# Optimization experiments

Measured on AMD Instinct MI355X. Metric: run time of the kernel, lower is better.

Reference implementation:

```python
"""Two-layer conditioned hybrid decoder trunk (causal).

Layer 0 (even): adaLN-modulated pre-RMSNorm -> one combined input projection whose
columns are split between an RG-LRU recurrent group (Griffin) and a stick-breaking
attention group -> concatenation of both group outputs -> one output projection ->
gated residual; then adaLN-modulated conv-gated MLP.
Layer 1 (odd): adaLN-modulated pre-RMSNorm -> sliding-window (128) grouped-query
attention with learned per-head sinks and QK-norm -> gated residual; then the
conv-gated MLP.

Inputs:  x (BATCH, SEQ, D_MODEL) float32, c (BATCH, D_MODEL) float32, parameters.
Output:  (BATCH, SEQ, D_MODEL).
"""
import jax, jax.numpy as jnp
from jax import lax
import numpy as np

D_MODEL = 1024
BATCH = 16
SEQ = 2048
DEPTH = 2

HEAD_DIM = 64
EPS = 1e-6
LRU_WIDTH = D_MODEL // 2
LRU_BLOCKS = 8
LRU_BLOCK = LRU_WIDTH // LRU_BLOCKS
LRU_CONV = 4
LRU_C = 8.0
SB_HEADS = 8
SB_WIDTH = SB_HEADS * HEAD_DIM
Q_BLOCK = 128
N_EVEN_SPLITS = 5
SWA_HEADS = D_MODEL // HEAD_DIM
SWA_KV_HEADS = 4
SWA_GROUP = SWA_HEADS // SWA_KV_HEADS
WINDOW = 128
D_FF = 2816
FFN_CONV = 3
N_EVEN = (DEPTH + 1) // 2
N_ODD = DEPTH // 2


def rms_norm(x, g):
    xf = x.astype(jnp.float32)
    y = xf * lax.rsqrt(jnp.mean(xf * xf, axis=-1, keepdims=True) + EPS)
    return (y * g.astype(jnp.float32)).astype(x.dtype)


def causal_dwconv(x, w, b):
    k_width, ch = w.shape
    y = lax.conv_general_dilated(
        x, w[:, None, :].astype(x.dtype), window_strides=(1,),
        padding=[(k_width - 1, 0)], dimension_numbers=("NWC", "WIO", "NWC"),
        feature_group_count=ch)
    return y + b.astype(x.dtype)


def adaln_params(c, w, b):
    m = jax.nn.silu(c) @ w + b
    return [t[:, None, :] for t in jnp.split(m, 6, axis=-1)]


def rg_lru(x, wa, ba, wx, bx, lam):
    bsz, seq, width = x.shape
    xb = x.reshape(bsz, seq, LRU_BLOCKS, LRU_BLOCK)
    r = jax.nn.sigmoid((jnp.einsum("bsnk,nkj->bsnj", xb, wa).reshape(bsz, seq, width) + ba).astype(jnp.float32))
    i = jax.nn.sigmoid((jnp.einsum("bsnk,nkj->bsnj", xb, wx).reshape(bsz, seq, width) + bx).astype(jnp.float32))
    log_a = -LRU_C * r * jax.nn.softplus(-lam.astype(jnp.float32))
    a = jnp.exp(log_a)
    u = jnp.sqrt(-jnp.expm1(2.0 * log_a)) * (i * x.astype(jnp.float32))

    def combine(e1, e2):
        a1, b1 = e1
        a2, b2 = e2
        return a1 * a2, a2 * b1 + b2

    _, h = lax.associative_scan(combine, (a, u), axis=1)
    return h.astype(x.dtype)


def stick_breaking(q, k, v):
    bsz, seq, heads, dh = q.shape
    nb = seq // Q_BLOCK
    scale = 1.0 / np.sqrt(dh)
    qb = q.reshape(bsz, nb, Q_BLOCK, heads, dh).transpose(1, 0, 3, 2, 4)
    kh = k.transpose(0, 2, 1, 3)
    vh = v.transpose(0, 2, 1, 3)
    kpos = jnp.arange(seq)

    def block(args):
        qi, blk = args
        z = jnp.einsum("bhqd,bhkd->bhqk", qi, kh).astype(jnp.float32) * scale
        qpos = blk * Q_BLOCK + jnp.arange(Q_BLOCK)
        mask = kpos[None, :] < qpos[:, None]
        sp = jnp.where(mask, jax.nn.softplus(z), 0.0)
        rev = lax.cumsum(sp, axis=3, reverse=True)
        w = jnp.exp(jnp.where(mask, z - rev, -jnp.inf))
        return jnp.einsum("bhqk,bhkd->bhqd", w.astype(v.dtype), vh)

    out = lax.map(block, (qb, jnp.arange(nb)))
    return out.transpose(1, 0, 3, 2, 4).reshape(bsz, seq, heads * dh)


def swa_sinks(q, k, v, sinks):
    bsz, seq, _, dh = q.shape
    nb = seq // WINDOW
    scale = 1.0 / np.sqrt(dh)
    qb = q.reshape(bsz, nb, WINDOW, SWA_KV_HEADS, SWA_GROUP, dh)

    def banded(t):
        tb = t.reshape(bsz, nb, WINDOW, SWA_KV_HEADS, dh)
        prev = jnp.concatenate([jnp.zeros_like(tb[:, :1]), tb[:, :-1]], axis=1)
        return jnp.concatenate([prev, tb], axis=2)

    kk, vv = banded(k), banded(v)
    s = jnp.einsum("bnqkgd,bnjkd->bnkgqj", qb, kk).astype(jnp.float32) * scale
    i = jnp.arange(WINDOW)[:, None]
    j = jnp.arange(2 * WINDOW)[None, :]
    band = (j > i) & (j <= i + WINDOW)
    blk = jnp.arange(nb)[:, None, None]
    mask = band[None] & ((j >= WINDOW)[None] | (blk > 0))
    s = jnp.where(mask[None, :, None, None], s, -jnp.inf)
    sink = sinks.astype(jnp.float32).reshape(SWA_KV_HEADS, SWA_GROUP)[None, None, :, :, None, None]
    m = jnp.maximum(jnp.max(s, axis=-1, keepdims=True), sink)
    p = jnp.exp(s - m)
    p = p / (jnp.sum(p, axis=-1, keepdims=True) + jnp.exp(sink - m))
    out = jnp.einsum("bnkgqj,bnjkd->bnqkgd", p.astype(v.dtype), vv)
    return out.reshape(bsz, seq, SWA_HEADS * dh)


def conv_ffn(h, w_gate, w_up, conv_w, conv_b, w_down):
    a = causal_dwconv(h @ w_gate, conv_w, conv_b)
    return (jax.nn.silu(a) * (h @ w_up)) @ w_down


def setup_inputs(seed: int = 0) -> dict:
    key = jax.random.key(seed)
    ks = iter(jax.random.split(key, 40))

    def nrm(shape, scale):
        return jax.random.normal(next(ks), shape, jnp.float32) * scale

    d = D_MODEL
    u = jax.random.uniform(next(ks), (N_EVEN, LRU_WIDTH), jnp.float32, minval=0.9, maxval=0.999)
    a0 = u ** (1.0 / LRU_C)
    lam = jnp.log(a0) - jnp.log1p(-a0)
    return {
        "x": nrm((BATCH, SEQ, d), 1.0),
        "c": nrm((BATCH, d), 1.0),
        "ada_w": nrm((DEPTH, d, 6 * d), 0.5 * d ** -0.5),
        "ada_b": nrm((DEPTH, 6 * d), 0.02),
        "norm_mix_g": 1.0 + nrm((DEPTH, d), 0.02),
        "norm_ffn_g": 1.0 + nrm((DEPTH, d), 0.02),
        "ev_w_in": nrm((N_EVEN, d, N_EVEN_SPLITS * LRU_WIDTH), d ** -0.5),
        "ev_conv_w": nrm((N_EVEN, LRU_CONV, LRU_WIDTH), LRU_CONV ** -0.5),
        "ev_conv_b": nrm((N_EVEN, LRU_WIDTH), 0.02),
        "ev_wa": nrm((N_EVEN, LRU_BLOCKS, LRU_BLOCK, LRU_BLOCK), LRU_BLOCK ** -0.5),
        "ev_ba": nrm((N_EVEN, LRU_WIDTH), 0.02),
        "ev_wx": nrm((N_EVEN, LRU_BLOCKS, LRU_BLOCK, LRU_BLOCK), LRU_BLOCK ** -0.5),
        "ev_bx": nrm((N_EVEN, LRU_WIDTH), 0.02),
        "ev_lam": lam,
        "ev_qn_g": 1.0 + nrm((N_EVEN, HEAD_DIM), 0.02),
        "ev_kn_g": 1.0 + nrm((N_EVEN, HEAD_DIM), 0.02),
        "ev_w_out": nrm((N_EVEN, LRU_WIDTH + SB_WIDTH, d), (LRU_WIDTH + SB_WIDTH) ** -0.5),
        "od_w_in": nrm((N_ODD, d, (SWA_HEADS + 2 * SWA_KV_HEADS) * HEAD_DIM), d ** -0.5),
        "od_qn_g": 1.0 + nrm((N_ODD, HEAD_DIM), 0.02),
        "od_kn_g": 1.0 + nrm((N_ODD, HEAD_DIM), 0.02),
        "od_sinks": nrm((N_ODD, SWA_HEADS), 1.0),
        "od_w_out": nrm((N_ODD, SWA_HEADS * HEAD_DIM, d), (SWA_HEADS * HEAD_DIM) ** -0.5),
        "ffn_w_gate": nrm((DEPTH, d, D_FF), d ** -0.5),
        "ffn_w_up": nrm((DEPTH, d, D_FF), d ** -0.5),
        "ffn_conv_w": nrm((DEPTH, FFN_CONV, D_FF), FFN_CONV ** -0.5),
        "ffn_conv_b": nrm((DEPTH, D_FF), 0.02),
        "ffn_w_down": nrm((DEPTH, D_FF, d), D_FF ** -0.5),
    }


def reference(x, c, ada_w, ada_b, norm_mix_g, norm_ffn_g,
              ev_w_in, ev_conv_w, ev_conv_b, ev_wa, ev_ba, ev_wx, ev_bx, ev_lam,
              ev_qn_g, ev_kn_g, ev_w_out,
              od_w_in, od_qn_g, od_kn_g, od_sinks, od_w_out,
              ffn_w_gate, ffn_w_up, ffn_conv_w, ffn_conv_b, ffn_w_down):
    bsz, seq, _ = x.shape
    for layer in range(DEPTH):
        sh1, sc1, g1, sh2, sc2, g2 = adaln_params(c, ada_w[layer], ada_b[layer])
        h = rms_norm(x, norm_mix_g[layer]) * (1.0 + sc1) + sh1
        if layer % 2 == 0:
            e = layer // 2
            xr, gr, q, k, v = jnp.split(h @ ev_w_in[e], N_EVEN_SPLITS, axis=-1)
            xr = causal_dwconv(xr, ev_conv_w[e], ev_conv_b[e])
            hr = rg_lru(xr, ev_wa[e], ev_ba[e], ev_wx[e], ev_bx[e], ev_lam[e])
            ya = hr * jax.nn.gelu(gr)
            q = rms_norm(q.reshape(bsz, seq, SB_HEADS, HEAD_DIM), ev_qn_g[e])
            k = rms_norm(k.reshape(bsz, seq, SB_HEADS, HEAD_DIM), ev_kn_g[e])
            v = v.reshape(bsz, seq, SB_HEADS, HEAD_DIM)
            yb = stick_breaking(q, k, v)
            mix = jnp.concatenate([ya, yb], axis=-1) @ ev_w_out[e]
        else:
            o = layer // 2
            p = h @ od_w_in[o]
            q_w = SWA_HEADS * HEAD_DIM
            kv_w = SWA_KV_HEADS * HEAD_DIM
            q = rms_norm(p[..., :q_w].reshape(bsz, seq, SWA_HEADS, HEAD_DIM), od_qn_g[o])
            k = rms_norm(p[..., q_w:q_w + kv_w].reshape(bsz, seq, SWA_KV_HEADS, HEAD_DIM), od_kn_g[o])
            v = p[..., q_w + kv_w:].reshape(bsz, seq, SWA_KV_HEADS, HEAD_DIM)
            mix = swa_sinks(q, k, v, od_sinks[o]) @ od_w_out[o]
        x = x + g1 * mix
        h = rms_norm(x, norm_ffn_g[layer]) * (1.0 + sc2) + sh2
        x = x + g2 * conv_ffn(h, ffn_w_gate[layer], ffn_w_up[layer], ffn_conv_w[layer],
                              ffn_conv_b[layer], ffn_w_down[layer])
    return x
```

## Files before the change

kernel.hip:

```cpp
#include <hip/hip_runtime.h>
#include <hip/hip_cooperative_groups.h>
#include <cstdio>
#include <cstdint>
namespace cg = cooperative_groups;

#define LAS __attribute__((address_space(3)))
typedef unsigned short bf16_t;
typedef short bf16x8 __attribute__((ext_vector_type(8)));
typedef short s16x4 __attribute__((ext_vector_type(4)));
typedef float f32x4 __attribute__((ext_vector_type(4)));
typedef float f32x2 __attribute__((ext_vector_type(2)));
typedef float f32x16 __attribute__((ext_vector_type(16)));
typedef unsigned u32x4 __attribute__((ext_vector_type(4)));
typedef unsigned u32x2 __attribute__((ext_vector_type(2)));
typedef __bf16 bf2_t __attribute__((ext_vector_type(2)));

__device__ __forceinline__ unsigned pk2(float lo, float hi) { f32x2 v = {lo, hi}; bf2_t r = __builtin_convertvector(v, bf2_t); return __builtin_bit_cast(unsigned, r); }
__device__ __forceinline__ float bflo(unsigned u) { return __uint_as_float(u << 16); }
__device__ __forceinline__ float bfhi(unsigned u) { return __uint_as_float(u & 0xffff0000u); }
#define LDS_WAIT() asm volatile("s_waitcnt lgkmcnt(0)" ::: "memory")
__device__ __forceinline__ float sx(float v, int mask, int lane) { return __int_as_float(__builtin_amdgcn_ds_bpermute((lane ^ mask) << 2, __float_as_int(v))); }

constexpr int NB = 16, SEQ = 2048, DM = 1024, M = NB * SEQ, FF = 2816;
constexpr float EPS = 1e-6f;
// ... 363 lines not shown
    const bf16_t* kg = K + (rowbase + srow) * 512 + h * 64 + spc * 8;
    const bf16_t* vg = V + (rowbase + srow) * 512 + h * 64 + spc * 8;
    LAS unsigned* flags = (LAS unsigned*)(lds + SB_FLAG);
    __syncthreads();
    u32x4 kreg = *(const u32x4*)(kg + (size_t)(nkt - 1) * 64 * 512), vreg = *(const u32x4*)(vg + (size_t)(nkt - 1) * 64 * 512);
    *(LAS u32x4*)(lds + srow * KSTR + spc * 16) = kreg; *(LAS u32x4*)(lds + SB_VOFF + srow * VSTR + spc * 16) = vreg;
    __syncthreads();
    int cur = 0;
    const int q4 = (lane & 15) >> 2, p4 = lane & 3, blk = (lane >> 4) & 1;
    const int vlane_off = (4 * hh + q4) * VSTR + 8 * (4 * blk + p4);
    for (int kt = nkt - 1; kt >= 0; --kt) {
        if (kt > 0) { kreg = *(const u32x4*)(kg + (size_t)(kt - 1) * 64 * 512); vreg = *(const u32x4*)(vg + (size_t)(kt - 1) * 64 * 512); }
        const LAS unsigned char* kb_ = lds + cur * KBUF; const LAS unsigned char* vb_ = lds + SB_VOFF + cur * VBUF;
        bool wdone = __all(carry >= 160.0f);
        if (!wdone) {
#pragma unroll
            for (int kb = 1; kb >= 0; --kb) {
                const int kb32 = 2 * kt + kb;
                if (kb32 <= qblk) {
                    const bool diag = (kb32 == qblk);
                    f32x16 z;
#pragma unroll
                    for (int i = 0; i < 16; ++i) z[i] = 0.f;
#pragma unroll
                    for (int s = 0; s < 4; ++s) { const bf16x8 a = *(const LAS bf16x8*)(kb_ + (32 * kb + r) * KSTR + 32 * s + 16 * hh); z = MFMA32(a, qf[s], z); }
                    float sp[16];
#pragma unroll
                    for (int i = 0; i < 16; ++i) {
                        const float e = __builtin_amdgcn_exp2f(z[i]);
                        float v = __builtin_amdgcn_logf(1.0f + e);
                        if (diag && !(crow(i, hh) < r)) v = 0.f;
                        sp[i] = v;
                    }
                    float G[4], Gp[4];
#pragma unroll
                    for (int g = 0; g < 4; ++g) { G[g] = (sp[4 * g] + sp[4 * g + 1]) + (sp[4 * g + 2] + sp[4 * g + 3]); Gp[g] = sx(G[g], 32, lane); }
                    float suf = carry; float w[16];
#pragma unroll
                    for (int g = 3; g >= 0; --g) {
                        float run = suf + (hh == 0 ? Gp[g] : 0.f);
#pragma unroll
                        for (int i = 4 * g + 3; i >= 4 * g; --i) {
                            run += sp[i];
                            float wv = __builtin_amdgcn_exp2f(z[i] - run);
                            if (diag && !(crow(i, hh) < r)) wv = 0.f;
                            w[i] = wv;
                        }
                        suf += G[g] + Gp[g];
                    }
                    carry = suf;
#pragma unroll
                    for (int s = 0; s < 2; ++s) {
                        const bf16x8 pf = pack8(w[8 * s], w[8 * s + 1], w[8 * s + 2], w[8 * s + 3], w[8 * s + 4], w[8 * s + 5], w[8 * s + 6], w[8 * s + 7]);
                        const LAS unsigned char* vp = vb_ + (32 * kb + 16 * s) * VSTR + vlane_off;
                        const bf16x8 a0 = tr8(vp, 8 * VSTR), a1 = tr8(vp + 64, 8 * VSTR);
                        O0 = MFMA32(a0, pf, O0); O1 = MFMA32(a1, pf, O1);
                    }
                }
            }
            wdone = __all(carry >= 160.0f);
        }
        if (kt > 0) { *(LAS u32x4*)(lds + (cur ^ 1) * KBUF + srow * KSTR + spc * 16) = kreg; *(LAS u32x4*)(lds + SB_VOFF + (cur ^ 1) * VBUF + srow * VSTR + spc * 16) = vreg; }
        if (lane == 0) flags[(kt & 1) * 8 + wid] = wdone ? 1u : 0u;
        __syncthreads();
        unsigned alld = 1u;
#pragma unroll
        for (int w8 = 0; w8 < 8; ++w8) alld &= flags[(kt & 1) * 8 + w8];
        if (alld) break;
        cur ^= 1;
    }
    bf16_t* yp = Y + (rowbase + qw0 + r) * 1024 + 512 + h * 64 + 4 * hh;
#pragma unroll
    for (int g = 0; g < 4; ++g) {
        u32x2 w0; w0.x = pk2(O0[4 * g], O0[4 * g + 1]); w0.y = pk2(O0[4 * g + 2], O0[4 * g + 3]); *(u32x2*)(yp + 8 * g) = w0;
        u32x2 w1; w1.x = pk2(O1[4 * g], O1[4 * g + 1]); w1.y = pk2(O1[4 * g + 2], O1[4 * g + 3]); *(u32x2*)(yp + 32 + 8 * g) = w1;
    }
}

constexpr int SW_VOFF = 192 * KSTR;
__device__ __forceinline__ void swa_unit(LAS unsigned char* lds, const bf16_t* Q, const bf16_t* K, const bf16_t* V, const float* sinks, bf16_t* Y, int b, int kvh, int qc, int tid, int wid, int lane) {
    const int r = lane & 31, hh = lane >> 5;
    const int head = 4 * kvh + (wid >> 1), qsub = wid & 1;
    const int qw0 = 64 * qc + 32 * qsub;
    const size_t rowbase = (size_t)b * SEQ;
    const int kbase = 64 * qc - 128;
    __syncthreads();
#pragma unroll
    for (int it = 0; it < 3; ++it) {
        const int idx = tid + it * 512, srow = idx >> 3, spc = idx & 7, kpos = kbase + srow;
        u32x4 kv = (u32x4){0u, 0u, 0u, 0u}, vv = (u32x4){0u, 0u, 0u, 0u};
        if (kpos >= 0) { kv = *(const u32x4*)(K + (rowbase + kpos) * 256 + kvh * 64 + spc * 8); vv = *(const u32x4*)(V + (rowbase + kpos) * 256 + kvh * 64 + spc * 8); }
        *(LAS u32x4*)(lds + srow * KSTR + spc * 16) = kv; *(LAS u32x4*)(lds + SW_VOFF + srow * VSTR + spc * 16) = vv;
    }
    bf16x8 qf[4];
    { const bf16_t* qp = Q + (rowbase + qw0 + r) * 1024 + head * 64 + 8 * hh;
#pragma unroll
      for (int s = 0; s < 4; ++s) qf[s] = *(const bf16x8*)(qp + 16 * s); }
    __syncthreads();
    f32x16 O0, O1;
#pragma unroll
    for (int i = 0; i < 16; ++i) { O0[i] = 0.f; O1[i] = 0.f; }
    float mrun = sinks[head] * LOG2E, lsum = (hh == 0) ? 1.0f : 0.0f;
    const int q4 = (lane & 15) >> 2, p4 = lane & 3, blk = (lane >> 4) & 1;
    const int vlane_off = (4 * hh + q4) * VSTR + 8 * (4 * blk + p4);
#pragma unroll
    for (int j = 0; j < 5; ++j) {
        const int rb = qsub + j;
        const int key0 = kbase + 32 * rb;
        if (key0 >= 0) {
            f32x16 z;
#pragma unroll
            for (int i = 0; i < 16; ++i) z[i] = 0.f;
#pragma unroll
            for (int s = 0; s < 4; ++s) { const bf16x8 a = *(const LAS bf16x8*)(lds + (32 * rb + r) * KSTR + 32 * s + 16 * hh); z = MFMA32(a, qf[s], z); }
            float bm = -3.0e38f;
#pragma unroll
            for (int i = 0; i < 16; ++i) {
                bool valid = true;
                if (j == 0) valid = (crow(i, hh) > r);
                if (j == 4) valid = (crow(i, hh) <= r);
                if (!valid) z[i] = -3.0e38f;
                bm = fmaxf(bm, z[i]);
            }
            bm = fmaxf(bm, sx(bm, 32, lane));
            const float mnew = fmaxf(mrun, bm);
            const float alpha = __builtin_amdgcn_exp2f(mrun - mnew);
            mrun = mnew;
            float w[16]; float ps = 0.f;
#pragma unroll
            for (int i = 0; i < 16; ++i) { w[i] = __builtin_amdgcn_exp2f(z[i] - mnew); ps += w[i]; }
            lsum = lsum * alpha + ps;
#pragma unroll
            for (int i = 0; i < 16; ++i) { O0[i] *= alpha; O1[i] *= alpha; }
#pragma unroll
            for (int s = 0; s < 2; ++s) {
                const bf16x8 pf = pack8(w[8 * s], w[8 * s + 1], w[8 * s + 2], w[8 * s + 3], w[8 * s + 4], w[8 * s + 5], w[8 * s + 6], w[8 * s + 7]);
                const LAS unsigned char* vp = lds + SW_VOFF + (32 * rb + 16 * s) * VSTR + vlane_off;
                const bf16x8 a0 = tr8(vp, 8 * VSTR), a1 = tr8(vp + 64, 8 * VSTR);
                O0 = MFMA32(a0, pf, O0); O1 = MFMA32(a1, pf, O1);
            }
        }
    }
    lsum += sx(lsum, 32, lane);
    const float inv = 1.0f / lsum;
    bf16_t* yp = Y + (rowbase + qw0 + r) * 1024 + head * 64 + 4 * hh;
#pragma unroll
    for (int g = 0; g < 4; ++g) {
        u32x2 w0; w0.x = pk2(O0[4 * g] * inv, O0[4 * g + 1] * inv); w0.y = pk2(O0[4 * g + 2] * inv, O0[4 * g + 3] * inv); *(u32x2*)(yp + 8 * g) = w0;
        u32x2 w1; w1.x = pk2(O1[4 * g] * inv, O1[4 * g + 1] * inv); w1.y = pk2(O1[4 * g + 2] * inv, O1[4 * g + 3] * inv); *(u32x2*)(yp + 32 + 8 * g) = w1;
    }
}

constexpr int XCS = 68;
struct LruArgs { const bf16_t* XR; const bf16_t* GR; bf16_t* Y; const float* convw; const float* convb; const float* wa; const float* ba; const float* wx; const float* bx; const float* lam; };
__device__ __forceinline__ void lru_item(LAS unsigned char* lds, const LruArgs& A, int item, int tid, int wid, int lane) {
    const int b = item >> 4, n = (item >> 1) & 7, half = item & 1;
    const int r = lane & 31, hh = lane >> 5;
    const int co = lane & 7, tsub = lane >> 3;
    const size_t rowbase = (size_t)b * SEQ;
    LAS float* xcw = (LAS float*)(lds + wid * (32 * XCS * 4));
    LAS float* exch = (LAS float*)(lds + 8 * (32 * XCS * 4));
    float cw[4][8], cbv[8];
#pragma unroll
    for (int k = 0; k < 4; ++k)
#pragma unroll
        for (int j = 0; j < 8; ++j) cw[k][j] = A.convw[k * 512 + 64 * n + 8 * co + j];
#pragma unroll
    for (int j = 0; j < 8; ++j) cbv[j] = A.convb[64 * n + 8 * co + j];
    bf16x8 waf[4], wxf[4];
#pragma unroll
    for (int s = 0; s < 4; ++s) {
        float ta[8], tx[8];
#pragma unroll
        for (int j = 0; j < 8; ++j) { const int idx = (n * 64 + 16 * s + 8 * hh + j) * 64 + 32 * half + r; ta[j] = A.wa[idx]; tx[j] = A.wx[idx]; }
        waf[s] = pack8(ta[0], ta[1], ta[2], ta[3], ta[4], ta[5], ta[6], ta[7]);
        wxf[s] = pack8(tx[0], tx[1], tx[2], tx[3], tx[4], tx[5], tx[6], tx[7]);
    }
    const int c = 64 * n + 32 * half + r;
    const float ba_c = A.ba[c], bx_c = A.bx[c];
    const float lam_c = A.lam[c];
    const float spl2 = 8.0f * (fmaxf(-lam_c, 0.f) + log1pf(expf(-fabsf(lam_c)))) * LOG2E;
    __syncthreads();
    float hin = 0.f;
    for (int pass = 0; pass < 2; ++pass) {
        float hstate = hin, Aw = 1.0f;
        for (int blk = 0; blk < 8; ++blk) {
            const int tb = 256 * wid + 32 * blk;
#pragma unroll
            for (int p = 0; p < 4; ++p) {
                const int tl = 8 * p + tsub, t = tb + tl;
                float av[8];
#pragma unroll
                for (int j = 0; j < 8; ++j) av[j] = cbv[j];
#pragma unroll
                for (int k = 0; k < 4; ++k) {
                    const int tt = t - 3 + k;
                    if (tt >= 0) {
                        const u32x4 raw = *(const u32x4*)(A.XR + (rowbase + tt) * 512 + 64 * n + 8 * co);
                        av[0] += cw[k][0] * bflo(raw.x); av[1] += cw[k][1] * bfhi(raw.x); av[2] += cw[k][2] * bflo(raw.y); av[3] += cw[k][3] * bfhi(raw.y);
                        av[4] += cw[k][4] * bflo(raw.z); av[5] += cw[k][5] * bfhi(raw.z); av[6] += cw[k][6] * bflo(raw.w); av[7] += cw[k][7] * bfhi(raw.w);
                    }
                }
                *(LAS f32x4*)(xcw + tl * XCS + 8 * co) = (f32x4){av[0], av[1], av[2], av[3]};
                *(LAS f32x4*)(xcw + tl * XCS + 8 * co + 4) = (f32x4){av[4], av[5], av[6], av[7]};
            }
            LDS_WAIT();
            f32x16 R, I;
#pragma unroll
            for (int i = 0; i < 16; ++i) { R[i] = 0.f; I[i] = 0.f; }
#pragma unroll
            for (int s = 0; s < 4; ++s) {
                const f32x4 a0 = *(const LAS f32x4*)(xcw + r * XCS + 16 * s + 8 * hh), a1 = *(const LAS f32x4*)(xcw + r * XCS + 16 * s + 8 * hh + 4);
                const bf16x8 af = pack8(a0[0], a0[1], a0[2], a0[3], a1[0], a1[1], a1[2], a1[3]);
                R = MFMA32(af, waf[s], R); I = MFMA32(af, wxf[s], I);
            }
            float av_[16], uv_[16];
#pragma unroll
            for (int i = 0; i < 16; ++i) {
                const float xcf = xcw[crow(i, hh) * XCS + 32 * half + r];
                const float rr = __builtin_amdgcn_rcpf(1.0f + __builtin_amdgcn_exp2f(-(R[i] + ba_c) * LOG2E));
                const float ii = __builtin_amdgcn_rcpf(1.0f + __builtin_amdgcn_exp2f(-(I[i] + bx_c) * LOG2E));
                const float la2 = -rr * spl2;
                const float a = __builtin_amdgcn_exp2f(la2);
                const float y = la2 * (2.0f / LOG2E);
                const float om = (y > -0.25f) ? -y * (1.0f + y * (0.5f + y * ((1.0f / 6.0f) + y * ((1.0f / 24.0f) + y * (1.0f / 120.0f))))) : 1.0f - a * a;
                av_[i] = a; uv_[i] = sqrtf(om) * ii * xcf;
            }
            asm volatile("" ::: "memory");
            float Ag[4], Bg[4], pA[4], pB[4];
#pragma unroll
            for (int g = 0; g < 4; ++g) {
                Ag[g] = (av_[4 * g] * av_[4 * g + 1]) * (av_[4 * g + 2] * av_[4 * g + 3]);
                Bg[g] = ((uv_[4 * g] * av_[4 * g + 1] + uv_[4 * g + 1]) * av_[4 * g + 2] + uv_[4 * g + 2]) * av_[4 * g + 3] + uv_[4 * g + 3];
                pA[g] = sx(Ag[g], 32, lane); pB[g] = sx(Bg[g], 32, lane);
            }
            float hcur = hstate, start[4];
#pragma unroll
            for (int g = 0; g < 4; ++g) {
                const float A0 = hh == 0 ? Ag[g] : pA[g], B0 = hh == 0 ? Bg[g] : pB[g];
                const float A1 = hh == 0 ? pA[g] : Ag[g], B1 = hh == 0 ? pB[g] : Bg[g];
                const float s0 = hcur; hcur = A0 * hcur + B0;
                const float s1 = hcur; hcur = A1 * hcur + B1;
                start[g] = hh == 0 ? s0 : s1; Aw *= A0 * A1;
            }
            if (pass == 1) {
#pragma unroll
                for (int g = 0; g < 4; ++g) {
                    float hv = start[g];
#pragma unroll
                    for (int i = 4 * g; i < 4 * g + 4; ++i) {
                        hv = av_[i] * hv + uv_[i];
                        const size_t row = rowbase + tb + crow(i, hh);
                        const float gv = bflo((unsigned)A.GR[row * 512 + c]);
                        const float yy = 0.7978845608028654f * (gv + 0.044715f * gv * gv * gv);
                        const float ge = gv * __builtin_amdgcn_rcpf(1.0f + __builtin_amdgcn_exp2f(-2.0f * LOG2E * yy));
                        A.Y[row * 1024 + c] = (bf16_t)(pk2(hv * ge, 0.f) & 0xffffu);
                    }
                }
            }
            hstate = hcur;
        }
        if (pass == 0) {
            if (hh == 0) { exch[(wid * 32 + r) * 2] = Aw; exch[(wid * 32 + r) * 2 + 1] = hstate; }
            __syncthreads();
            hin = 0.f;
            for (int w8 = 0; w8 < wid; ++w8) hin = exch[(w8 * 32 + r) * 2] * hin + exch[(w8 * 32 + r) * 2 + 1];
        }
    }
}

__device__ __forceinline__ float wave_sum(float v, int lane) {
#pragma unroll
    for (int o = 1; o < 64; o <<= 1) v += sx(v, o, lane);
    return v;
}
__device__ __forceinline__ int headperm(int n) { return (n & ~255) | (((n >> 5) & 1) << 7) | (((n >> 6) & 3) << 5) | (n & 31); }
__device__ __forceinline__ void transpose_item(const float* W, int N, bf16_t* WT, int K, int dst_row0, int k0, int n0, LAS float* scr, int lane) {
    float tv[32];
#pragma unroll
    for (int i = 0; i < 32; ++i) { const int kk = 2 * i + (lane >> 5); tv[i] = W[(size_t)(k0 + kk) * N + n0 + (lane & 31)]; }
#pragma unroll
    for (int i = 0; i < 32; ++i) { const int kk = 2 * i + (lane >> 5); scr[kk * 33 + (lane & 31)] = tv[i]; }
    LDS_WAIT();
    const int c8 = lane & 7;
#pragma unroll
    for (int j = 0; j < 4; ++j) { const int n = (lane >> 3) + 8 * j; const LAS float* s = scr + (8 * c8) * 33 + n;
        u32x4 o; o.x = pk2(s[0 * 33], s[1 * 33]); o.y = pk2(s[2 * 33], s[3 * 33]); o.z = pk2(s[4 * 33], s[5 * 33]); o.w = pk2(s[6 * 33], s[7 * 33]);
        *(u32x4*)(WT + (size_t)(dst_row0 + n) * K + k0 + 8 * c8) = o; }
    LDS_WAIT();
}


#define XB_TMO      128
#define XB_XCNT(j)  (256  + 64 * (j))
#define XB_XSUB(j)  (1280 + 64 * (j))
#define XB_XGEN(j)  (2304 + 64 * (j))
#define XB_TOP      3328
#define XB_TOPGEN   3392
#define XCD_BAR_WORDS 3456
#define XB_SPIN_CAP (1u << 20)
__device__ __forceinline__ unsigned xb_ld(unsigned* p)              { return __hip_atomic_load(p, __ATOMIC_RELAXED, __HIP_MEMORY_SCOPE_AGENT); }
__device__ __forceinline__ unsigned xb_add(unsigned* p, unsigned v) { return __hip_atomic_fetch_add(p, v, __ATOMIC_RELAXED, __HIP_MEMORY_SCOPE_AGENT); }
__device__ __forceinline__ unsigned xb_xcc_id() { return (unsigned)__builtin_amdgcn_s_getreg((3 << 11) | 20) & 0xFu; }
#define XB_SPIN(cond, bar) do { unsigned _sp = 0; while (cond) { __builtin_amdgcn_s_sleep(1); \
    if ((++_sp & 255u) == 0u) { if (xb_ld(&(bar)[XB_TMO])) break; if (_sp > XB_SPIN_CAP) { atomicAdd(&(bar)[XB_TMO], 1u); break; } } } } while (0)
struct XcdBarrier { unsigned* bar; unsigned x; volatile LAS unsigned* st; };
__device__ __forceinline__ void xcd_barrier_complete(unsigned* bar, unsigned x, unsigned& nloc, unsigned& nx) {
    const unsigned G = gridDim.x * gridDim.y * gridDim.z;
    unsigned sum, cnt, mine, sp = 0u;
    for (;;) {
        sum = 0u; cnt = 0u; mine = 0u;
#pragma unroll
        for (unsigned j = 0; j < 16; ++j) { const unsigned c = xb_ld(&bar[XB_XCNT(j)]); sum += c; cnt += (c > 0u) ? 1u : 0u; mine = (j == x) ? c : mine; }
        if (sum == G) break;
        __builtin_amdgcn_s_sleep(1);
        if ((++sp & 255u) == 0u) { if (xb_ld(&bar[XB_TMO])) break; if (sp > XB_SPIN_CAP) { atomicAdd(&bar[XB_TMO], 1u); break; } }
    }
    nloc = mine > 0u ? mine : 1u; nx = cnt > 0u ? cnt : 1u;
}
__device__ __forceinline__ void xcd_barrier(const XcdBarrier& b, const bool leader) {
    asm volatile("s_waitcnt vmcnt(0)" ::: "memory");
    __syncthreads();
    if (leader) {
        unsigned* bar = b.bar;
        __builtin_amdgcn_s_waitcnt(0);
        unsigned nloc = b.st[0], nx = b.st[1];
        if (nloc == 0u) { xcd_barrier_complete(bar, b.x, nloc, nx); b.st[0] = nloc; b.st[1] = nx; }
        const unsigned old = xb_add(&bar[XB_XSUB(b.x)], 1u);
        const unsigned gen = old / nloc;
        if (old + 1u == (gen + 1u) * nloc) {
            __builtin_amdgcn_fence(__ATOMIC_RELEASE, "agent");
            asm volatile("s_waitcnt vmcnt(0)" ::: "memory");
            const unsigned og = xb_add(&bar[XB_TOP], 1u);
            const unsigned tg = og / nx;
            if (og + 1u == (tg + 1u) * nx) xb_add(&bar[XB_TOPGEN], 1u);
            else XB_SPIN(xb_ld(&bar[XB_TOPGEN]) == tg, bar);
            __builtin_amdgcn_fence(__ATOMIC_ACQUIRE, "agent");
            xb_add(&bar[XB_XGEN(b.x)], 1u);
            asm volatile("s_waitcnt vmcnt(0)" ::: "memory");
        } else {
            XB_SPIN(xb_ld(&bar[XB_XGEN(b.x)]) == gen, bar);
            __builtin_amdgcn_fence(__ATOMIC_ACQUIRE, "agent");
            asm volatile("s_waitcnt vmcnt(0)" ::: "memory");
        }
    }
    __syncthreads();
}

struct Args { const float* in[27]; float* out; unsigned char* ws; };

__global__ void __launch_bounds__(512, 2) fwd_mega(Args args) {
    extern __shared__ __attribute__((aligned(16))) unsigned char lds_raw[];
    LAS unsigned char* lds = (LAS unsigned char*)lds_raw;
    cg::grid_group grid = cg::this_grid();
#define GSYNC_CG() do { if (args.ws == nullptr) grid.sync(); GSYNC(); } while (0)
#define GSYNC() do { int l_; asm volatile("v_mbcnt_lo_u32_b32 %0, -1, 0\n\tv_mbcnt_hi_u32_b32 %0, -1, %0" : "=v"(l_)); xcd_barrier(xbar, wid_s == 0 && l_ == 0); if (DUP_MASK & 4) xcd_barrier(xbar, wid_s == 0 && l_ == 0); } while (0)
    const int G = gridDim.x, bid = blockIdx.x, NGW = G * 8;
    const int wid_s = __builtin_amdgcn_readfirstlane((int)threadIdx.x >> 6);
    XcdBarrier xbar;
    {
        volatile LAS unsigned* st = (volatile LAS unsigned*)(lds + 139264);
        if (threadIdx.x < 4) st[threadIdx.x] = 0u;
        __syncthreads();
        xbar.bar = (unsigned*)(args.ws + WS_BAR); xbar.x = xb_xcc_id(); xbar.st = st;
        if (threadIdx.x == 0) (void)xb_add(&xbar.bar[XB_XCNT(xbar.x)], 1u);
    }
#define PHASE_IDS int lane_; asm volatile("v_mbcnt_lo_u32_b32 %0, -1, 0\n\tv_mbcnt_hi_u32_b32 %0, -1, %0" : "=v"(lane_)); const int lane = lane_ & 63; const int wid = wid_s; const int tid = wid * 64 + lane; const int gw = bid * 8 + wid; (void)gw;
    unsigned char* ws = args.ws;
    const float* x = args.in[0]; const float* cc = args.in[1]; const float* ada_w = args.in[2]; const float* ada_b = args.in[3];
    const float* norm_mix_g = args.in[4]; const float* norm_ffn_g = args.in[5];
    float* MOD = (float*)(ws + WS_MOD); float* SHW = (float*)(ws + WS_SHW);
    float* SSQ0 = (float*)(ws + WS_SSQ0); float* SSQ1 = (float*)(ws + WS_SSQ1); float* SSQ2 = (float*)(ws + WS_SSQ2); float* SSQ3 = (float*)(ws + WS_SSQ3);
    bf16_t* XG = (bf16_t*)(ws + WS_XG); bf16_t* PB = (bf16_t*)(ws + WS_P); bf16_t* YB = (bf16_t*)(ws + WS_Y); bf16_t* ACT = (bf16_t*)(ws + WS_ACT); bf16_t* XS = (bf16_t*)(ws + WS_XS);
    float* HALO = (float*)(ws + WS_HALO); float* FIXP = (float*)(ws + WS_FIXP); float* FIXU = (float*)(ws + WS_FIXU);
    bf16_t* W_IN0 = (bf16_t*)(ws + WS_W_IN0); bf16_t* W_OUT0 = (bf16_t*)(ws + WS_W_OUT0); bf16_t* W_GU0 = (bf16_t*)(ws + WS_W_GU0); bf16_t* W_DN0 = (bf16_t*)(ws + WS_W_DN0);
    bf16_t* W_IN1 = (bf16_t*)(ws + WS_W_IN1); bf16_t* W_OUT1 = (bf16_t*)(ws + WS_W_OUT1); bf16_t* W_GU1 = (bf16_t*)(ws + WS_W_GU1); bf16_t* W_DN1 = (bf16_t*)(ws + WS_W_DN1);

    for (int prep = 0; prep < ((DUP_MASK & 8) ? 2 : 1); ++prep) {
    for (int item = bid; item < 256; item += G) {
        PHASE_IDS
        const int l = item >> 7, chunk = item & 127;
        LAS float* sl = (LAS float*)lds;
        LAS float* part = (LAS float*)(lds + 65536);
        __syncthreads();
        for (int idx = tid; idx < 16384; idx += 512) { const float v = cc[idx]; sl[idx] = v / (1.0f + __expf(-v)); }
        __syncthreads();
        float acc[16];
#pragma unroll
        for (int bb = 0; bb < 16; ++bb) acc[bb] = 0.f;
        const int colc = chunk * 48 + (lane < 48 ? lane : 47);
        const float* Wp = ada_w + (size_t)l * 1024 * 6144 + colc;
        for (int k = 128 * wid; k < 128 * wid + 128; k += 16) {
            float wv[16];
#pragma unroll
            for (int j = 0; j < 16; ++j) wv[j] = Wp[(size_t)(k + j) * 6144];
#pragma unroll
            for (int j4 = 0; j4 < 4; ++j4)
#pragma unroll
                for (int bb = 0; bb < 16; ++bb) { const f32x4 s4 = *(const LAS f32x4*)(sl + bb * 1024 + k + 4 * j4); acc[bb] += (s4[0] * wv[4 * j4] + s4[1] * wv[4 * j4 + 1]) + (s4[2] * wv[4 * j4 + 2] + s4[3] * wv[4 * j4 + 3]); }
        }
#pragma unroll
        for (int bb = 0; bb < 16; ++bb) part[(wid * 16 + bb) * 64 + lane] = acc[bb];
        __syncthreads();
        for (int o = tid; o < 1024; o += 512) {
            const int bb = o >> 6, cl = o & 63;
            if (cl < 48) {
                float sacc = ada_b[l * 6144 + chunk * 48 + cl];
#pragma unroll
                for (int w8 = 0; w8 < 8; ++w8) sacc += part[(w8 * 16 + bb) * 64 + cl];
                MOD[((size_t)l * 16 + bb) * 6144 + chunk * 48 + cl] = sacc;
            }
        }
        __syncthreads();
    }
    {
        PHASE_IDS
        LAS float* scr = (LAS float*)(lds + wid * 16384);
        constexpr int NITEMS = 1280 + 512 + 3 * 1408 + 768 + 512 + 3 * 1408;
        for (int it = gw; it < NITEMS; it += NGW) {
            int rI = it; const float* W; int N, K; bf16_t* WT; int mapk;
            if (rI < 1280) { W = args.in[6]; N = 2560; K = 1024; WT = W_IN0; mapk = 1; }
// ... 228 lines not shown
```

Before: 2.104 ms.

## Restructure RG-LRU scan into chunked single-pass with prefetched LDS staging

The recurrent LRU item now walks the sequence in eight 256-step chunks shared by all waves instead of each wave owning a 256-step span and doing two passes. Raw inputs and gate values for the next chunk are prefetched into registers while the current chunk is processed from LDS, and a carry is passed between chunks through a per-chunk cross-wave exchange. This removes the duplicated conv/MFMA/gate work of the old two-pass scheme and the scattered global reads. Conv and projection weights are moved from registers into LDS to relieve register pressure. The cost is two block-wide barriers per chunk and a larger LDS footprint.

```diff
diff --git a/kernel.hip b/kernel.hip
--- a/kernel.hip
+++ b/kernel.hip
@@ -539,121 +539,138 @@
 }
 
 constexpr int XCS = 68;
+constexpr int LR_RAWSTR = 144, LR_GR = 37376, LR_XCW = 53760, LR_EXCH = 123392, LR_CW = 125440  , LR_WF = 126720  ;
 struct LruArgs { const bf16_t* XR; const bf16_t* GR; bf16_t* Y; const float* convw; const float* convb; const float* wa; const float* ba; const float* wx; const float* bx; const float* lam; };
 __device__ __forceinline__ void lru_item(LAS unsigned char* lds, const LruArgs& A, int item, int tid, int wid, int lane) {
     const int b = item >> 4, n = (item >> 1) & 7, half = item & 1;
     const int r = lane & 31, hh = lane >> 5;
     const int co = lane & 7, tsub = lane >> 3;
     const size_t rowbase = (size_t)b * SEQ;
-    LAS float* xcw = (LAS float*)(lds + wid * (32 * XCS * 4));
-    LAS float* exch = (LAS float*)(lds + 8 * (32 * XCS * 4));
-    float cw[4][8], cbv[8];
-#pragma unroll
-    for (int k = 0; k < 4; ++k)
-#pragma unroll
-        for (int j = 0; j < 8; ++j) cw[k][j] = A.convw[k * 512 + 64 * n + 8 * co + j];
-#pragma unroll
-    for (int j = 0; j < 8; ++j) cbv[j] = A.convb[64 * n + 8 * co + j];
-    bf16x8 waf[4], wxf[4];
-#pragma unroll
-    for (int s = 0; s < 4; ++s) {
-        float ta[8], tx[8];
-#pragma unroll
-        for (int j = 0; j < 8; ++j) { const int idx = (n * 64 + 16 * s + 8 * hh + j) * 64 + 32 * half + r; ta[j] = A.wa[idx]; tx[j] = A.wx[idx]; }
-        waf[s] = pack8(ta[0], ta[1], ta[2], ta[3], ta[4], ta[5], ta[6], ta[7]);
-        wxf[s] = pack8(tx[0], tx[1], tx[2], tx[3], tx[4], tx[5], tx[6], tx[7]);
+    LAS float* xcw = (LAS float*)(lds + LR_XCW + wid * (32 * XCS * 4));
+    LAS float* exch = (LAS float*)(lds + LR_EXCH);
+    __syncthreads();
+    {
+        LAS float* cwl = (LAS float*)(lds + LR_CW);
+#pragma unroll
+        for (int k = 0; k < 4; ++k)
+#pragma unroll
+            for (int j = 0; j < 8; ++j) cwl[k * 64 + 8 * co + j] = A.convw[k * 512 + 64 * n + 8 * co + j];
+#pragma unroll
+        for (int j = 0; j < 8; ++j) cwl[256 + 8 * co + j] = A.convb[64 * n + 8 * co + j];
+#pragma unroll
+        for (int s = 0; s < 4; ++s) {
+            float ta[8], tx[8];
+#pragma unroll
+            for (int j = 0; j < 8; ++j) { const int idx = (n * 64 + 16 * s + 8 * hh + j) * 64 + 32 * half + r; ta[j] = A.wa[idx]; tx[j] = A.wx[idx]; }
+            *(LAS bf16x8*)(lds + LR_WF + (2 * s) * 1024 + lane * 16) = pack8(ta[0], ta[1], ta[2], ta[3], ta[4], ta[5], ta[6], ta[7]);
+            *(LAS bf16x8*)(lds + LR_WF + (2 * s + 1) * 1024 + lane * 16) = pack8(tx[0], tx[1], tx[2], tx[3], tx[4], tx[5], tx[6], tx[7]);
+        }
     }
     const int c = 64 * n + 32 * half + r;
     const float ba_c = A.ba[c], bx_c = A.bx[c];
     const float lam_c = A.lam[c];
     const float spl2 = 8.0f * (fmaxf(-lam_c, 0.f) + log1pf(expf(-fabsf(lam_c)))) * LOG2E;
-    __syncthreads();
-    float hin = 0.f;
-    for (int pass = 0; pass < 2; ++pass) {
-        float hstate = hin, Aw = 1.0f;
-        for (int blk = 0; blk < 8; ++blk) {
-            const int tb = 256 * wid + 32 * blk;
-#pragma unroll
-            for (int p = 0; p < 4; ++p) {
-                const int tl = 8 * p + tsub, t = tb + tl;
-                float av[8];
-#pragma unroll
-                for (int j = 0; j < 8; ++j) av[j] = cbv[j];
-#pragma unroll
-                for (int k = 0; k < 4; ++k) {
-                    const int tt = t - 3 + k;
-                    if (tt >= 0) {
-                        const u32x4 raw = *(const u32x4*)(A.XR + (rowbase + tt) * 512 + 64 * n + 8 * co);
-                        av[0] += cw[k][0] * bflo(raw.x); av[1] += cw[k][1] * bfhi(raw.x); av[2] += cw[k][2] * bflo(raw.y); av[3] += cw[k][3] * bfhi(raw.y);
-                        av[4] += cw[k][4] * bflo(raw.z); av[5] += cw[k][5] * bfhi(raw.z); av[6] += cw[k][6] * bflo(raw.w); av[7] += cw[k][7] * bfhi(raw.w);
-                    }
-                }
-                *(LAS f32x4*)(xcw + tl * XCS + 8 * co) = (f32x4){av[0], av[1], av[2], av[3]};
-                *(LAS f32x4*)(xcw + tl * XCS + 8 * co + 4) = (f32x4){av[4], av[5], av[6], av[7]};
-            }
-            LDS_WAIT();
-            f32x16 R, I;
-#pragma unroll
-            for (int i = 0; i < 16; ++i) { R[i] = 0.f; I[i] = 0.f; }
-#pragma unroll
-            for (int s = 0; s < 4; ++s) {
-                const f32x4 a0 = *(const LAS f32x4*)(xcw + r * XCS + 16 * s + 8 * hh), a1 = *(const LAS f32x4*)(xcw + r * XCS + 16 * s + 8 * hh + 4);
-                const bf16x8 af = pack8(a0[0], a0[1], a0[2], a0[3], a1[0], a1[1], a1[2], a1[3]);
-                R = MFMA32(af, waf[s], R); I = MFMA32(af, wxf[s], I);
-            }
-            float av_[16], uv_[16];
-#pragma unroll
-            for (int i = 0; i < 16; ++i) {
-                const float xcf = xcw[crow(i, hh) * XCS + 32 * half + r];
-                const float rr = __builtin_amdgcn_rcpf(1.0f + __builtin_amdgcn_exp2f(-(R[i] + ba_c) * LOG2E));
-                const float ii = __builtin_amdgcn_rcpf(1.0f + __builtin_amdgcn_exp2f(-(I[i] + bx_c) * LOG2E));
-                const float la2 = -rr * spl2;
-                const float a = __builtin_amdgcn_exp2f(la2);
-                const float y = la2 * (2.0f / LOG2E);
-                const float om = (y > -0.25f) ? -y * (1.0f + y * (0.5f + y * ((1.0f / 6.0f) + y * ((1.0f / 24.0f) + y * (1.0f / 120.0f))))) : 1.0f - a * a;
-                av_[i] = a; uv_[i] = sqrtf(om) * ii * xcf;
-            }
-            asm volatile("" ::: "memory");
-            float Ag[4], Bg[4], pA[4], pB[4];
-#pragma unroll
-            for (int g = 0; g < 4; ++g) {
-                Ag[g] = (av_[4 * g] * av_[4 * g + 1]) * (av_[4 * g + 2] * av_[4 * g + 3]);
-                Bg[g] = ((uv_[4 * g] * av_[4 * g + 1] + uv_[4 * g + 1]) * av_[4 * g + 2] + uv_[4 * g + 2]) * av_[4 * g + 3] + uv_[4 * g + 3];
-                pA[g] = sx(Ag[g], 32, lane); pB[g] = sx(Bg[g], 32, lane);
-            }
-            float hcur = hstate, start[4];
-#pragma unroll
-            for (int g = 0; g < 4; ++g) {
-                const float A0 = hh == 0 ? Ag[g] : pA[g], B0 = hh == 0 ? Bg[g] : pB[g];
-                const float A1 = hh == 0 ? pA[g] : Ag[g], B1 = hh == 0 ? pB[g] : Bg[g];
-                const float s0 = hcur; hcur = A0 * hcur + B0;
-                const float s1 = hcur; hcur = A1 * hcur + B1;
-                start[g] = hh == 0 ? s0 : s1; Aw *= A0 * A1;
-            }
-            if (pass == 1) {
-#pragma unroll
-                for (int g = 0; g < 4; ++g) {
-                    float hv = start[g];
-#pragma unroll
-                    for (int i = 4 * g; i < 4 * g + 4; ++i) {
-                        hv = av_[i] * hv + uv_[i];
-                        const size_t row = rowbase + tb + crow(i, hh);
-                        const float gv = bflo((unsigned)A.GR[row * 512 + c]);
-                        const float yy = 0.7978845608028654f * (gv + 0.044715f * gv * gv * gv);
-                        const float ge = gv * __builtin_amdgcn_rcpf(1.0f + __builtin_amdgcn_exp2f(-2.0f * LOG2E * yy));
-                        A.Y[row * 1024 + c] = (bf16_t)(pk2(hv * ge, 0.f) & 0xffffu);
-                    }
-                }
-            }
-            hstate = hcur;
-        }
-        if (pass == 0) {
-            if (hh == 0) { exch[(wid * 32 + r) * 2] = Aw; exch[(wid * 32 + r) * 2 + 1] = hstate; }
-            __syncthreads();
-            hin = 0.f;
-            for (int w8 = 0; w8 < wid; ++w8) hin = exch[(w8 * 32 + r) * 2] * hin + exch[(w8 * 32 + r) * 2 + 1];
-        }
-    }
+    u32x4 praw[5], pgr[2];
+    const bf16_t* xrb = A.XR + rowbase * 512 + 64 * n;
+    const bf16_t* grb = A.GR + rowbase * 512 + 64 * n + 32 * half;
+#define LRU_LOAD(cc) do { \
+        _Pragma("unroll") for (int i_ = 0; i_ < 5; ++i_) { const int idx = tid + 512 * i_, j = idx >> 3, pc = idx & 7, pos = 256 * (cc) - 3 + j; \
+            praw[i_] = (u32x4){0u, 0u, 0u, 0u}; if (idx < 2072 && pos >= 0) praw[i_] = *(const u32x4*)(xrb + (size_t)pos * 512 + 8 * pc); } \
+        _Pragma("unroll") for (int i_ = 0; i_ < 2; ++i_) { const int idx = tid + 512 * i_, j = idx >> 2, pc = idx & 3; \
+            pgr[i_] = *(const u32x4*)(grb + (size_t)(256 * (cc) + j) * 512 + 8 * pc); } } while (0)
+    LRU_LOAD(0);
+    float carry = 0.f;
+    for (int cch = 0; cch < 8; ++cch) {
+        __syncthreads();
+#pragma unroll
+        for (int i_ = 0; i_ < 5; ++i_) { const int idx = tid + 512 * i_; if (idx < 2072) *(LAS u32x4*)(lds + (idx >> 3) * LR_RAWSTR + (idx & 7) * 16) = praw[i_]; }
+#pragma unroll
+        for (int i_ = 0; i_ < 2; ++i_) { const int idx = tid + 512 * i_; *(LAS u32x4*)(lds + LR_GR + (idx >> 2) * 64 + (idx & 3) * 16) = pgr[i_]; }
+        if (cch < 7) LRU_LOAD(cch + 1);
+        __syncthreads();
+        float cw[4][8], cbv[8];
+        {
+            const LAS float* cwl = (const LAS float*)(lds + LR_CW);
+#pragma unroll
+            for (int k = 0; k < 4; ++k) { const f32x4 t0 = *(const LAS f32x4*)(cwl + k * 64 + 8 * co), t1 = *(const LAS f32x4*)(cwl + k * 64 + 8 * co + 4);
+                cw[k][0] = t0[0]; cw[k][1] = t0[1]; cw[k][2] = t0[2]; cw[k][3] = t0[3]; cw[k][4] = t1[0]; cw[k][5] = t1[1]; cw[k][6] = t1[2]; cw[k][7] = t1[3]; }
+            const f32x4 t0 = *(const LAS f32x4*)(cwl + 256 + 8 * co), t1 = *(const LAS f32x4*)(cwl + 256 + 8 * co + 4);
+            cbv[0] = t0[0]; cbv[1] = t0[1]; cbv[2] = t0[2]; cbv[3] = t0[3]; cbv[4] = t1[0]; cbv[5] = t1[1]; cbv[6] = t1[2]; cbv[7] = t1[3];
+        }
+#pragma unroll
+        for (int p = 0; p < 4; ++p) {
+            const int tl = 8 * p + tsub;
+            float av[8];
+#pragma unroll
+            for (int j = 0; j < 8; ++j) av[j] = cbv[j];
+#pragma unroll
+            for (int k = 0; k < 4; ++k) {
+                const u32x4 raw = *(const LAS u32x4*)(lds + (32 * wid + tl + k) * LR_RAWSTR + co * 16);
+                av[0] += cw[k][0] * bflo(raw.x); av[1] += cw[k][1] * bfhi(raw.x); av[2] += cw[k][2] * bflo(raw.y); av[3] += cw[k][3] * bfhi(raw.y);
+                av[4] += cw[k][4] * bflo(raw.z); av[5] += cw[k][5] * bfhi(raw.z); av[6] += cw[k][6] * bflo(raw.w); av[7] += cw[k][7] * bfhi(raw.w);
+            }
+            *(LAS f32x4*)(xcw + tl * XCS + 8 * co) = (f32x4){av[0], av[1], av[2], av[3]};
+            *(LAS f32x4*)(xcw + tl * XCS + 8 * co + 4) = (f32x4){av[4], av[5], av[6], av[7]};
+        }
+        LDS_WAIT();
+        f32x16 R, I;
+#pragma unroll
+        for (int i = 0; i < 16; ++i) { R[i] = 0.f; I[i] = 0.f; }
+#pragma unroll
+        for (int s = 0; s < 4; ++s) {
+            const f32x4 a0 = *(const LAS f32x4*)(xcw + r * XCS + 16 * s + 8 * hh), a1 = *(const LAS f32x4*)(xcw + r * XCS + 16 * s + 8 * hh + 4);
+            const bf16x8 af = pack8(a0[0], a0[1], a0[2], a0[3], a1[0], a1[1], a1[2], a1[3]);
+            const bf16x8 wa_f = *(const LAS bf16x8*)(lds + LR_WF + (2 * s) * 1024 + lane * 16), wx_f = *(const LAS bf16x8*)(lds + LR_WF + (2 * s + 1) * 1024 + lane * 16);
+            R = MFMA32(af, wa_f, R); I = MFMA32(af, wx_f, I);
+        }
+        float av_[16], uv_[16];
+#pragma unroll
+        for (int i = 0; i < 16; ++i) {
+            const float xcf = xcw[crow(i, hh) * XCS + 32 * half + r];
+            const float rr = __builtin_amdgcn_rcpf(1.0f + __builtin_amdgcn_exp2f(-(R[i] + ba_c) * LOG2E));
+            const float ii = __builtin_amdgcn_rcpf(1.0f + __builtin_amdgcn_exp2f(-(I[i] + bx_c) * LOG2E));
+            const float la2 = -rr * spl2;
+            const float a = __builtin_amdgcn_exp2f(la2);
+            const float y = la2 * (2.0f / LOG2E);
+            const float om = (y > -0.25f) ? -y * (1.0f + y * (0.5f + y * ((1.0f / 6.0f) + y * ((1.0f / 24.0f) + y * (1.0f / 120.0f))))) : 1.0f - a * a;
+            av_[i] = a; uv_[i] = sqrtf(om) * ii * xcf;
+        }
+        asm volatile("" ::: "memory");
+        float Ag[4], Bg[4], pA[4], pB[4];
+#pragma unroll
+        for (int g = 0; g < 4; ++g) {
+            Ag[g] = (av_[4 * g] * av_[4 * g + 1]) * (av_[4 * g + 2] * av_[4 * g + 3]);
+            Bg[g] = ((uv_[4 * g] * av_[4 * g + 1] + uv_[4 * g + 1]) * av_[4 * g + 2] + uv_[4 * g + 2]) * av_[4 * g + 3] + uv_[4 * g + 3];
+            pA[g] = sx(Ag[g], 32, lane); pB[g] = sx(Bg[g], 32, lane);
+        }
+        float hcur = 0.f, acur = 1.0f;
+#pragma unroll
+        for (int g = 0; g < 4; ++g) {
+            const float A0 = hh == 0 ? Ag[g] : pA[g], B0 = hh == 0 ? Bg[g] : pB[g];
+            const float A1 = hh == 0 ? pA[g] : Ag[g], B1 = hh == 0 ? pB[g] : Bg[g];
+            const float s0 = hcur, c0 = acur; hcur = A0 * hcur + B0; acur *= A0;
+            const float s1 = hcur, c1 = acur; hcur = A1 * hcur + B1; acur *= A1;
+            float hv = hh == 0 ? s0 : s1, ac = hh == 0 ? c0 : c1;
+#pragma unroll
+            for (int i = 4 * g; i < 4 * g + 4; ++i) { hv = av_[i] * hv + uv_[i]; ac *= av_[i]; uv_[i] = hv; av_[i] = ac; }
+        }
+        if (hh == 0) { exch[(wid * 32 + r) * 2] = acur; exch[(wid * 32 + r) * 2 + 1] = hcur; }
+        __syncthreads();
+        float hin = carry, run = carry;
+#pragma unroll
+        for (int w8 = 0; w8 < 8; ++w8) { if (w8 == wid) hin = run; run = exch[(w8 * 32 + r) * 2] * run + exch[(w8 * 32 + r) * 2 + 1]; }
+        carry = run;
+#pragma unroll
+        for (int i = 0; i < 16; ++i) {
+            const int tl = crow(i, hh);
+            const float hv = uv_[i] + av_[i] * hin;
+            const float gv = bflo((unsigned)*(const LAS unsigned short*)(lds + LR_GR + (32 * wid + tl) * 64 + r * 2));
+            const float yy = 0.7978845608028654f * (gv + 0.044715f * gv * gv * gv);
+            const float ge = gv * __builtin_amdgcn_rcpf(1.0f + __builtin_amdgcn_exp2f(-2.0f * LOG2E * yy));
+            A.Y[(rowbase + 256 * cch + 32 * wid + tl) * 1024 + c] = (bf16_t)(pk2(hv * ge, 0.f) & 0xffffu);
+        }
+    }
+#undef LRU_LOAD
 }
 
 __device__ __forceinline__ float wave_sum(float v, int lane) {
```

New measurement: 1.995 ms. 1.05x faster.
